# Kernel optimization log

Measured on AMD Instinct MI355X. Metric: run time of the kernel, lower is better.

## Reference

```python
"""Hybrid parallel-branch decoder layer (Griffin-style gated merge) with a causal
Conformer convolution branch and a causal LongNet-style dilated sliding-window
attention branch, both widened Mamba-style with a SiLU gate path, under adaLN
conditioning.

Inputs:
  x          (BATCH, SEQ, D_MODEL) float32   residual stream
  c          (BATCH, D_MODEL)      float32   per-sequence conditioning vector
  positions  (BATCH, SEQ)          int32     absolute token positions (rotary)
  per-layer parameters stacked over a leading DEPTH axis, plus final norm gain
Output:
  (BATCH, SEQ, D_MODEL)
"""
import jax, jax.numpy as jnp
from jax import lax
import numpy as np

D_MODEL = 1024
BATCH = 4
SEQ = 8192
DEPTH = 1

CONV_WIDTH = 1024
CONV_SIZE = 31
HEAD_DIM = 64
HEADS_PER_GROUP = 8
DILATION_GROUPS = ((128, 1), (512, 4), (2048, 16))
N_GROUPS = len(DILATION_GROUPS)
N_ATT_HEADS = N_GROUPS * HEADS_PER_GROUP
ATT_QKV = N_ATT_HEADS * HEAD_DIM
ATT_OUT = HEADS_PER_GROUP * HEAD_DIM
ROT_DIM = HEAD_DIM // 4
ROPE_THETA = 500000.0
BLOCK = 128
MAX_POS_OFFSET = 4096
EPS = 1e-6
NEG_INF = -1e30

IN_SPLITS = (CONV_WIDTH, CONV_WIDTH, CONV_WIDTH,
             ATT_QKV, ATT_QKV, ATT_QKV, ATT_OUT,
             D_MODEL, D_MODEL)
IN_COLS = sum(IN_SPLITS)


def _rmsnorm(x, g):
    xf = x.astype(jnp.float32)
    y = xf * lax.rsqrt(jnp.mean(xf * xf, axis=-1, keepdims=True) + EPS)
    return (y * g.astype(jnp.float32)).astype(x.dtype)


def _layernorm(x, g, b):
    xf = x.astype(jnp.float32)
    mu = jnp.mean(xf, axis=-1, keepdims=True)
    var = jnp.mean(jnp.square(xf - mu), axis=-1, keepdims=True)
    y = (xf - mu) * lax.rsqrt(var + EPS)
    return (y * g.astype(jnp.float32) + b.astype(jnp.float32)).astype(x.dtype)


def _partial_rope(t, positions):
    half = ROT_DIM // 2
    inv_freq = ROPE_THETA ** (-(jnp.arange(half, dtype=jnp.float32) * 2.0 / ROT_DIM))
    ang = positions.astype(jnp.float32)[..., None] * inv_freq
    cos = jnp.cos(ang)[:, :, None, :]
    sin = jnp.sin(ang)[:, :, None, :]
    tf = t.astype(jnp.float32)
    t1, t2 = tf[..., :half], tf[..., half:ROT_DIM]
    out = jnp.concatenate([t1 * cos - t2 * sin, t2 * cos + t1 * sin, tf[..., ROT_DIM:]], axis=-1)
    return out.astype(t.dtype)


def _dilated_window_group(q, k, v, window, dilation):
    """Causal dilated window attention: query t attends keys t, t-d, ..., t-window.
    q, k, v: (B, S, H, E). Keys are gathered by stride: the sequence is split into
    `dilation` residue subsequences, on which the pattern is a banded window of
    window//dilation steps, evaluated over 128-query blocks with one previous block.
    Returns normalised output (B,S,H,E), row max (B,S,H), softmax denominator (B,S,H)."""
    b, s, h, e = q.shape
    L = s // dilation
    w_sub = window // dilation
    nb = -(-L // BLOCK)
    lp = nb * BLOCK

    def to_sub(t):
        return t.reshape(b, L, dilation, h, e).transpose(0, 2, 3, 1, 4)

    qs, ks, vs = to_sub(q), to_sub(k), to_sub(v)
    qs = jnp.pad(qs, ((0, 0), (0, 0), (0, 0), (0, lp - L), (0, 0)))
    ks = jnp.pad(ks, ((0, 0), (0, 0), (0, 0), (BLOCK, lp - L), (0, 0)))
    vs = jnp.pad(vs, ((0, 0), (0, 0), (0, 0), (BLOCK, lp - L), (0, 0)))
    qb = qs.reshape(b, dilation, h, nb, BLOCK, e)

    def band(t):
        prev = t[:, :, :, :lp].reshape(b, dilation, h, nb, BLOCK, e)
        cur = t[:, :, :, BLOCK:].reshape(b, dilation, h, nb, BLOCK, e)
        return jnp.concatenate([prev, cur], axis=-2)

    kb, vb = band(ks), band(vs)
    scores = jnp.einsum('bdhnqe,bdhnke->bdhnqk', qb.astype(jnp.float32),
                        kb.astype(jnp.float32)) * (e ** -0.5)
    qi = jnp.arange(BLOCK)[:, None]
    kj = jnp.arange(2 * BLOCK)[None, :]
    dist = qi + BLOCK - kj
    key_idx = jnp.arange(nb)[:, None, None] * BLOCK - BLOCK + kj[None]
    mask = (dist >= 0) & (dist <= w_sub) & (key_idx >= 0)
    scores = jnp.where(mask, scores, NEG_INF)
    m = jnp.max(scores, axis=-1)
    p = jnp.exp(scores - m[..., None])
    den = jnp.sum(p, axis=-1)
    o = jnp.einsum('bdhnqk,bdhnke->bdhnqe', p, vb.astype(jnp.float32)) / den[..., None]

    def from_sub(t):
        tail = t.shape[5:]
        t = t.reshape((b, dilation, h, lp) + tail)[:, :, :, :L]
        t = jnp.moveaxis(t, 3, 1)
        return t.reshape((b, s, h) + tail)

    return from_sub(o), from_sub(m), from_sub(den)


def setup_inputs(seed: int = 0) -> dict:
    key = jax.random.key(seed)
    ks = jax.random.split(key, 16)
    f32 = jnp.float32
    x = jax.random.normal(ks[0], (BATCH, SEQ, D_MODEL), f32)
    c = jax.random.normal(ks[1], (BATCH, D_MODEL), f32)
    positions = (jnp.arange(SEQ, dtype=jnp.int32)[None, :]
                 + jax.random.randint(ks[2], (BATCH, 1), 0, MAX_POS_OFFSET, dtype=jnp.int32))
    norm_g = 1.0 + 0.05 * jax.random.normal(ks[3], (DEPTH, D_MODEL), f32)
    w_ada = 0.5 * D_MODEL ** -0.5 * jax.random.normal(ks[4], (DEPTH, D_MODEL, 3 * D_MODEL), f32)
    b_ada = 0.02 * jax.random.normal(ks[5], (DEPTH, 3 * D_MODEL), f32)
    w_in = D_MODEL ** -0.5 * jax.random.normal(ks[6], (DEPTH, D_MODEL, IN_COLS), f32)
    conv_w = CONV_SIZE ** -0.5 * jax.random.normal(ks[7], (DEPTH, CONV_SIZE, CONV_WIDTH), f32)
    conv_b = 0.02 * jax.random.normal(ks[8], (DEPTH, CONV_WIDTH), f32)
    conv_ln_g = 1.0 + 0.05 * jax.random.normal(ks[9], (DEPTH, CONV_WIDTH), f32)
    conv_ln_b = 0.02 * jax.random.normal(ks[10], (DEPTH, CONV_WIDTH), f32)
    w_conv_out = CONV_WIDTH ** -0.5 * jax.random.normal(ks[11], (DEPTH, CONV_WIDTH, D_MODEL), f32)
    w_att_out = ATT_OUT ** -0.5 * jax.random.normal(ks[12], (DEPTH, ATT_OUT, D_MODEL), f32)
    w_o = D_MODEL ** -0.5 * jax.random.normal(ks[13], (DEPTH, D_MODEL, D_MODEL), f32)
    final_g = 1.0 + 0.05 * jax.random.normal(ks[14], (D_MODEL,), f32)
    return {"x": x, "c": c, "positions": positions, "norm_g": norm_g,
            "w_ada": w_ada, "b_ada": b_ada, "w_in": w_in, "conv_w": conv_w,
            "conv_b": conv_b, "conv_ln_g": conv_ln_g, "conv_ln_b": conv_ln_b,
            "w_conv_out": w_conv_out, "w_att_out": w_att_out, "w_o": w_o,
            "final_g": final_g}


def reference(x, c, positions, norm_g, w_ada, b_ada, w_in, conv_w, conv_b, conv_ln_g,
              conv_ln_b, w_conv_out, w_att_out, w_o, final_g):
    b, s, _ = x.shape
    split_idx = np.cumsum(IN_SPLITS)[:-1].tolist()
    for layer in range(DEPTH):
        mod = c @ w_ada[layer] + b_ada[layer]
        shift, scale, gate = [t[:, None, :] for t in jnp.split(mod, 3, axis=-1)]
        h = _rmsnorm(x, norm_g[layer]) * (1.0 + scale) + shift

        proj = h @ w_in[layer]
        (glu_a, glu_b, z_conv, q, k, v, z_att, g_conv, g_att) = jnp.split(proj, split_idx, axis=-1)

        u = glu_a * jax.nn.sigmoid(glu_b)
        u = lax.conv_general_dilated(
            u, conv_w[layer][:, None, :].astype(u.dtype), window_strides=(1,),
            padding=[(CONV_SIZE - 1, 0)], dimension_numbers=('NWC', 'WIO', 'NWC'),
            feature_group_count=CONV_WIDTH) + conv_b[layer]
        u = jax.nn.silu(_layernorm(u, conv_ln_g[layer], conv_ln_b[layer]))
        y_conv = (u * jax.nn.silu(z_conv)) @ w_conv_out[layer]

        q = _partial_rope(q.reshape(b, s, N_ATT_HEADS, HEAD_DIM), positions)
        k = _partial_rope(k.reshape(b, s, N_ATT_HEADS, HEAD_DIM), positions)
        v = v.reshape(b, s, N_ATT_HEADS, HEAD_DIM)
        outs, maxes, dens = [], [], []
        for gi, (window, dilation) in enumerate(DILATION_GROUPS):
            sl = slice(gi * HEADS_PER_GROUP, (gi + 1) * HEADS_PER_GROUP)
            o_g, m_g, d_g = _dilated_window_group(q[:, :, sl], k[:, :, sl], v[:, :, sl],
                                                  window, dilation)
            outs.append(o_g); maxes.append(m_g); dens.append(d_g)
        m_all = jnp.maximum(jnp.maximum(maxes[0], maxes[1]), maxes[2])
        wts = [d_g * jnp.exp(m_g - m_all) for m_g, d_g in zip(maxes, dens)]
        w_sum = wts[0] + wts[1] + wts[2]
        att = (wts[0][..., None] * outs[0] + wts[1][..., None] * outs[1]
               + wts[2][..., None] * outs[2]) / w_sum[..., None]
        att = att.reshape(b, s, ATT_OUT).astype(x.dtype)
        y_att = (att * jax.nn.silu(z_att)) @ w_att_out[layer]

        merged = jax.nn.sigmoid(g_conv) * y_conv + jax.nn.sigmoid(g_att) * y_att
        x = x + gate * (merged @ w_o[layer])
    return _rmsnorm(x, final_g)
```

## Files before the change

kernel.hip:

```cpp
#include <hip/hip_runtime.h>
#include <hip/hip_cooperative_groups.h>
#include <cstdio>
#include <cstdint>
namespace cg = cooperative_groups;
#define LAS __attribute__((address_space(3)))
namespace pg8 {
#define PG8_LAS __attribute__((address_space(3)))
typedef unsigned short bf16_t;
typedef short bf16x8 __attribute__((ext_vector_type(8)));
typedef float f32x4 __attribute__((ext_vector_type(4)));
typedef unsigned u32x4 __attribute__((ext_vector_type(4)));
constexpr int BM = 256, BK = 64, HALF = 128, HTB = HALF * BK * 2  , STAGE_BYTES = 8 * HTB, NXCD = 8, WGM = 8;

__host__ __device__ __forceinline__ int lds_byte(int r, int c) { const int st = (r >> 4) * 2 + (c >> 5), rr = r & 15, cc = c & 31, ob = rr * 64 + cc * 2; return st * 1024 + (ob ^ (((ob >> 9) & 1) << 5)); }
__host__ __device__ __forceinline__ void stage_rc(int b, int& R, int& C) { const int st = b / 1024, sb = b % 1024, swz = sb ^ (((sb >> 9) & 1) << 5); R = (st >> 1) * 16 + swz / 64; C = (st & 1) * 32 + (swz % 64) / 2; }
__host__ __device__ __forceinline__ int perm32(int rho) { const int n = rho >> 4, i = rho & 15; return 8 * (i >> 2) + 4 * n + (i & 3); }

struct Unit { int pm, pn; };
struct Gemm { const bf16_t* A; const bf16_t* Bt; int M, N, K; };

struct StaticOrder {
    int nM, nN, nwg, G, c;
    __host__ __device__ void init(int M, int N, int G_, int c_) { nM = M / BM; nN = N / BM; nwg = nM * nN; G = G_; c = c_; }
    __host__ __device__ bool next(int i, Unit& u) const {
// ... 131 lines not shown
#define XB_TMO      128
#define XB_XCNT(j)  (256  + 64 * (j))
#define XB_XSUB(j)  (1280 + 64 * (j))
#define XB_XGEN(j)  (2304 + 64 * (j))
#define XB_TOP      3328
#define XB_TOPGEN   3392
#define XCD_BAR_WORDS 3456
#define XB_SPIN_CAP (1u << 18)

__device__ __forceinline__ unsigned xb_ld(unsigned* p)              { return __hip_atomic_load(p, __ATOMIC_RELAXED, __HIP_MEMORY_SCOPE_AGENT); }
__device__ __forceinline__ unsigned xb_add(unsigned* p, unsigned v) { return __hip_atomic_fetch_add(p, v, __ATOMIC_RELAXED, __HIP_MEMORY_SCOPE_AGENT); }
__device__ __forceinline__ unsigned xb_xcc_id() { return (unsigned)__builtin_amdgcn_s_getreg((3 << 11) | 20) & 0xFu; }
#define XB_SPIN(cond, bar) do { unsigned _sp = 0; while (cond) { __builtin_amdgcn_s_sleep(1); \
    if ((++_sp & 255u) == 0u) { if (xb_ld(&(bar)[XB_TMO])) break; if (_sp > XB_SPIN_CAP) { atomicAdd(&(bar)[XB_TMO], 1u); break; } } } } while (0)

struct XcdBarrier {
    unsigned* bar; unsigned x;
    volatile LAS unsigned* st;
};

__device__ __forceinline__ XcdBarrier xcd_barrier_post(unsigned* bar, volatile LAS unsigned* st) {
    XcdBarrier b; b.bar = bar; b.x = xb_xcc_id(); b.st = st;
    if (threadIdx.x == 0) (void)xb_add(&bar[XB_XCNT(b.x)], 1u);
    return b;
}
__device__ __forceinline__ void xcd_barrier_complete(unsigned* bar, unsigned x, unsigned& nloc, unsigned& nx) {
    const unsigned G = gridDim.x * gridDim.y * gridDim.z;
    unsigned sum, cnt, mine, sp = 0u;
    for (;;) {
        sum = 0u; cnt = 0u; mine = 0u;
#pragma unroll
        for (unsigned j = 0; j < 16; ++j) { const unsigned c = xb_ld(&bar[XB_XCNT(j)]); sum += c; cnt += (c > 0u) ? 1u : 0u; mine = (j == x) ? c : mine; }
        if (sum == G) break;
        __builtin_amdgcn_s_sleep(1);
        if ((++sp & 255u) == 0u) { if (xb_ld(&bar[XB_TMO])) break; if (sp > XB_SPIN_CAP) { atomicAdd(&bar[XB_TMO], 1u); break; } }
    }
    nloc = mine > 0u ? mine : 1u; nx = cnt > 0u ? cnt : 1u;
}

__device__ __forceinline__ void xcd_barrier(const XcdBarrier& b) {
    asm volatile("s_waitcnt vmcnt(0)" ::: "memory");
    __syncthreads();
    if (threadIdx.x == 0) {
        unsigned* bar = b.bar;
        __builtin_amdgcn_s_waitcnt(0);
        unsigned nloc = b.st[0], nx = b.st[1];
        if (nloc == 0u) { xcd_barrier_complete(bar, b.x, nloc, nx); b.st[0] = nloc; b.st[1] = nx; }
        const unsigned old = xb_add(&bar[XB_XSUB(b.x)], 1u);
        const unsigned gen = old / nloc;
        if (old + 1u == (gen + 1u) * nloc) {
            __builtin_amdgcn_fence(__ATOMIC_RELEASE, "agent");
            asm volatile("s_waitcnt vmcnt(0)" ::: "memory");
            const unsigned og = xb_add(&bar[XB_TOP], 1u);
            const unsigned tg = og / nx;
            if (og + 1u == (tg + 1u) * nx) xb_add(&bar[XB_TOPGEN], 1u);
            else XB_SPIN(xb_ld(&bar[XB_TOPGEN]) == tg, bar);
            __builtin_amdgcn_fence(__ATOMIC_ACQUIRE, "agent");
            xb_add(&bar[XB_XGEN(b.x)], 1u);
            asm volatile("s_waitcnt vmcnt(0)" ::: "memory");
        } else {
            XB_SPIN(xb_ld(&bar[XB_XGEN(b.x)]) == gen, bar);
            __builtin_amdgcn_fence(__ATOMIC_ACQUIRE, "agent");
            asm volatile("s_waitcnt vmcnt(0)" ::: "memory");
        }
    }
    __syncthreads();
}

typedef unsigned short bf16_t;
typedef short bf16x8 __attribute__((ext_vector_type(8)));
typedef short s16x4 __attribute__((ext_vector_type(4)));
typedef float f32x4 __attribute__((ext_vector_type(4)));
typedef unsigned u32x4 __attribute__((ext_vector_type(4)));
typedef unsigned u32x2 __attribute__((ext_vector_type(2)));
typedef float f32x2 __attribute__((ext_vector_type(2)));

constexpr int NB = 4, SEQ = 8192, DM = 1024, M = NB * SEQ, NIN = 10240, QP = 1536;
constexpr size_t MiB = 1u << 20;
constexpr size_t WS_BAR = 512 * 1024  , WS_MOD = 0, WS_CS = 1 * MiB, WS_SSQ = 3 * MiB, WS_LSE = 5 * MiB, WS_W1T = 8 * MiB, WS_WCO = 28 * MiB, WS_WAO = 30 * MiB, WS_WO = 31 * MiB,
                 WS_U = 36 * MiB, WS_ZC = 100 * MiB, WS_Q = 164 * MiB, WS_K = 260 * MiB, WS_V = 356 * MiB, WS_GA = 452 * MiB, WS_END = 484 * MiB;
constexpr size_t WS_MG = WS_U, WS_T = WS_K, WS_A2 = WS_V;
constexpr size_t DO_H = 0, DO_ZA = 64 * MiB, DO_GC = 96 * MiB;
constexpr int LDS_BYTES = 147456;
constexpr int REP_P0 = 1, REP_P1 = 1, REP_P3 = 1, REP_P4 = 1, REP_P5 = 1, REP_CONV = 1;
constexpr float QSCALE = 0.125f * 1.4426950408889634f;
constexpr float EPS = 1e-6f;

struct Params {
    const float *x, *c; const int* pos; const float *norm_g, *w_ada, *b_ada, *w_in, *conv_w, *conv_b, *ln_g, *ln_b, *w_co, *w_ao, *w_o, *final_g;
    float* out; unsigned char* ws;
    float f0, f1, f2, f3, f4, f5, f6, f7;
};

__device__ __forceinline__ unsigned pk2(float lo, float hi) { return pg8::cvt_pk_bf16(lo, hi); }
__device__ __forceinline__ float bflo(unsigned w) { return __uint_as_float(w << 16); }
__device__ __forceinline__ float bfhi(unsigned w) { return __uint_as_float(w & 0xffff0000u); }
__device__ __forceinline__ float sigm(float x) { return __builtin_amdgcn_rcpf(1.f + __expf(-x)); }
__device__ __forceinline__ float wave_sum(float v) {
#pragma unroll
    for (int o = 1; o < 64; o <<= 1) v += __shfl_xor(v, o);
    return v;
}
__device__ __forceinline__ u32x4 pack8(const f32x4 a, const f32x4 b) { u32x4 w; w.x = pk2(a[0], a[1]); w.y = pk2(a[2], a[3]); w.z = pk2(b[0], b[1]); w.w = pk2(b[2], b[3]); return w; }
__device__ __forceinline__ f32x4 sigm4(const f32x4 v) { return (f32x4){sigm(v[0]), sigm(v[1]), sigm(v[2]), sigm(v[3])}; }
__device__ __forceinline__ unsigned un8x4(const f32x4 s) {
    const unsigned a = (unsigned)(s[0] * 255.f + 0.5f), b = (unsigned)(s[1] * 255.f + 0.5f), c = (unsigned)(s[2] * 255.f + 0.5f), d = (unsigned)(s[3] * 255.f + 0.5f);
    return a | (b << 8) | (c << 16) | (d << 24);
}
__device__ __forceinline__ f32x4 deq8(unsigned w) { return (f32x4){(float)(w & 255u), (float)((w >> 8) & 255u), (float)((w >> 16) & 255u), (float)(w >> 24)} * (1.0f / 255.0f); }
__device__ __forceinline__ f32x4 bf4lo(unsigned w0, unsigned w1) { return (f32x4){bflo(w0), bfhi(w0), bflo(w1), bfhi(w1)}; }

__device__ __forceinline__ size_t qkv_off(int b, int g, int j, int t) { const int sh = 2 * g; return ((size_t)(((b * 3 + g) * 8 + j) * SEQ + ((t & ((1 << sh) - 1)) << (13 - sh)) + (t >> sh))) * 64; }

struct Epi1 {
    static constexpr bool PERM = true, AFTER_DRAIN = false;
    unsigned char *ws, *dout;
    __device__ __forceinline__ void operator()(const f32x4 (&acc)[2][2][4][2], const pg8::Unit& u, int wr, int wc, int fr, int fq) const {
        const int pn = u.pn, row0 = u.pm * 256 + wr * 64 + fr, cl = wc * 32 + 8 * fq;
        bf16_t* const U = (bf16_t*)(ws + WS_U); bf16_t* const ZC = (bf16_t*)(ws + WS_ZC); bf16_t* const Q = (bf16_t*)(ws + WS_Q); bf16_t* const K = (bf16_t*)(ws + WS_K); bf16_t* const V = (bf16_t*)(ws + WS_V);
        bf16_t* const ZA = (bf16_t*)(dout + DO_ZA); unsigned char* const GC8 = dout + DO_GC; unsigned char* const GA8 = ws + WS_GA; const float* const CS = (const float*)(ws + WS_CS);
        if (pn < 8) {
#pragma unroll
            for (int ai = 0; ai < 2; ++ai)
#pragma unroll
                for (int m = 0; m < 4; ++m) {
                    const size_t row = (size_t)(row0 + ai * 128 + m * 16);
                    const f32x4 a0 = acc[ai][0][m][0] * sigm4(acc[ai][1][m][0]), a1 = acc[ai][0][m][1] * sigm4(acc[ai][1][m][1]);
                    *(u32x4*)(U + row * 1024 + pn * 128 + cl) = pack8(a0, a1);
                }
        } else if (pn < 12 || pn == 30 || pn == 31) {
            bf16_t* base = pn < 12 ? ZC : ZA; const int pitch = pn < 12 ? 1024 : 512, col0 = (pn < 12 ? (pn - 8) : (pn - 30)) * 256 + cl;
#pragma unroll
            for (int ai = 0; ai < 2; ++ai)
#pragma unroll
                for (int m = 0; m < 4; ++m) {
                    const size_t row = (size_t)(row0 + ai * 128 + m * 16);
#pragma unroll
                    for (int bj = 0; bj < 2; ++bj) {
                        const f32x4 v0 = acc[ai][bj][m][0], v1 = acc[ai][bj][m][1];
                        *(u32x4*)(base + row * pitch + col0 + bj * 128) = pack8(v0 * sigm4(v0), v1 * sigm4(v1));
                    }
                }
        } else if (pn < 24) {
            const bool isq = pn < 18; bf16_t* base = isq ? Q : K; const int pl = pn - (isq ? 12 : 18), g = pl >> 1, dim0 = (wc & 1) * 32 + 8 * fq; const float sc = isq ? QSCALE : 1.0f;
            const bool rot = ((wc & 1) == 0) && (fq < 2);
#pragma unroll
            for (int ai = 0; ai < 2; ++ai)
#pragma unroll
                for (int m = 0; m < 4; ++m) {
                    const size_t row = (size_t)(row0 + ai * 128 + m * 16);
                    f32x4 cv = (f32x4){1.f, 1.f, 1.f, 1.f}, sv = (f32x4){0.f, 0.f, 0.f, 0.f};
                    if (rot) { cv = *(const f32x4*)(CS + row * 16 + 4 * fq); sv = *(const f32x4*)(CS + row * 16 + 8 + 4 * fq); }
#pragma unroll
                    for (int bj = 0; bj < 2; ++bj) {
                        const f32x4 v0 = acc[ai][bj][m][0], v1 = acc[ai][bj][m][1];
                        const f32x4 n0 = (v0 * cv - v1 * sv) * sc, n1 = (v1 * cv + v0 * sv) * sc;
                        *(u32x4*)(base + qkv_off((int)(row >> 13), g, (4 * pl + 2 * bj + (wc >> 1)) & 7, (int)(row & (SEQ - 1))) + dim0) = pack8(n0, n1);
                    }
                }
        } else if (pn < 30) {
            const int pl = pn - 24, g = pl >> 1, dim0 = (wc & 1) * 32 + 8 * fq;
#pragma unroll
            for (int ai = 0; ai < 2; ++ai)
#pragma unroll
                for (int m = 0; m < 4; ++m) {
                    const size_t row = (size_t)(row0 + ai * 128 + m * 16);
#pragma unroll
                    for (int bj = 0; bj < 2; ++bj) *(u32x4*)(V + qkv_off((int)(row >> 13), g, (4 * pl + 2 * bj + (wc >> 1)) & 7, (int)(row & (SEQ - 1))) + dim0) = pack8(acc[ai][bj][m][0], acc[ai][bj][m][1]);
                }
        } else {
            unsigned char* base = pn < 36 ? GC8 : GA8; const int col0 = (pn - (pn < 36 ? 32 : 36)) * 256 + cl;
#pragma unroll
            for (int ai = 0; ai < 2; ++ai)
#pragma unroll
                for (int m = 0; m < 4; ++m) {
                    const size_t row = (size_t)(row0 + ai * 128 + m * 16);
#pragma unroll
                    for (int bj = 0; bj < 2; ++bj) { u32x2 w; w.x = un8x4(sigm4(acc[ai][bj][m][0])); w.y = un8x4(sigm4(acc[ai][bj][m][1])); *(u32x2*)(base + row * 1024 + col0 + bj * 128) = w; }
                }
        }
    }
};
struct Epi3 {
    static constexpr bool PERM = true, AFTER_DRAIN = false;
    const unsigned char* GC8; bf16_t* T;
    __device__ __forceinline__ void operator()(const f32x4 (&acc)[2][2][4][2], const pg8::Unit& u, int wr, int wc, int fr, int fq) const {
        const int row0 = u.pm * 256 + wr * 64 + fr, col0 = u.pn * 256 + wc * 32 + 8 * fq;
#pragma unroll
        for (int ai = 0; ai < 2; ++ai)
#pragma unroll
            for (int m = 0; m < 4; ++m) {
                const size_t row = (size_t)(row0 + ai * 128 + m * 16);
#pragma unroll
                for (int bj = 0; bj < 2; ++bj) {
                    const u32x2 g = *(const u32x2*)(GC8 + row * 1024 + col0 + bj * 128);
                    *(u32x4*)(T + row * 1024 + col0 + bj * 128) = pack8(acc[ai][bj][m][0] * deq8(g.x), acc[ai][bj][m][1] * deq8(g.y));
                }
            }
    }
};
struct Epi4 {
    static constexpr bool PERM = true, AFTER_DRAIN = false;
    const unsigned char* GA8; const bf16_t* T; bf16_t* MG;
    __device__ __forceinline__ void operator()(const f32x4 (&acc)[2][2][4][2], const pg8::Unit& u, int wr, int wc, int fr, int fq) const {
        const int row0 = u.pm * 256 + wr * 64 + fr, col0 = u.pn * 256 + wc * 32 + 8 * fq;
#pragma unroll
        for (int ai = 0; ai < 2; ++ai)
#pragma unroll
            for (int m = 0; m < 4; ++m) {
                const size_t row = (size_t)(row0 + ai * 128 + m * 16);
#pragma unroll
                for (int bj = 0; bj < 2; ++bj) {
                    const u32x2 g = *(const u32x2*)(GA8 + row * 1024 + col0 + bj * 128);
                    const u32x4 t = *(const u32x4*)(T + row * 1024 + col0 + bj * 128);
                    *(u32x4*)(MG + row * 1024 + col0 + bj * 128) = pack8(bf4lo(t.x, t.y) + acc[ai][bj][m][0] * deq8(g.x), bf4lo(t.z, t.w) + acc[ai][bj][m][1] * deq8(g.y));
                }
            }
    }
};
struct Epi5 {
    static constexpr bool PERM = true, AFTER_DRAIN = false;
    const float* x; const float* MOD; float* out; float* SSQ;
    __device__ __forceinline__ void operator()(const f32x4 (&acc)[2][2][4][2], const pg8::Unit& u, int wr, int wc, int fr, int fq) const {
        const int row0 = u.pm * 256 + wr * 64 + fr, col0 = u.pn * 256 + wc * 32 + 8 * fq, b = u.pm >> 5;
        f32x4 gt[2][2];
#pragma unroll
        for (int bj = 0; bj < 2; ++bj) { gt[bj][0] = *(const f32x4*)(MOD + b * 3072 + 2048 + col0 + bj * 128); gt[bj][1] = *(const f32x4*)(MOD + b * 3072 + 2048 + col0 + bj * 128 + 4); }
#pragma unroll
        for (int ai = 0; ai < 2; ++ai)
#pragma unroll
            for (int m = 0; m < 4; ++m) {
                const size_t row = (size_t)(row0 + ai * 128 + m * 16);
                float ss = 0.f;
#pragma unroll
                for (int bj = 0; bj < 2; ++bj) {
                    const f32x4 xa = *(const f32x4*)(x + row * 1024 + col0 + bj * 128), xb = *(const f32x4*)(x + row * 1024 + col0 + bj * 128 + 4);
                    const f32x4 o0 = xa + gt[bj][0] * acc[ai][bj][m][0], o1 = xb + gt[bj][1] * acc[ai][bj][m][1];
                    *(f32x4*)(out + row * 1024 + col0 + bj * 128) = o0; *(f32x4*)(out + row * 1024 + col0 + bj * 128 + 4) = o1;
                    ss += (o0[0] * o0[0] + o0[1] * o0[1]) + (o0[2] * o0[2] + o0[3] * o0[3]) + (o1[0] * o1[0] + o1[1] * o1[1]) + (o1[2] * o1[2] + o1[3] * o1[3]);
                }
                ss += __shfl_xor(ss, 16); ss += __shfl_xor(ss, 32);
                if (fq == 0) SSQ[row * 16 + u.pn * 4 + wc] = ss;
            }
    }
};

__device__ __forceinline__ int src_col(int n) {
    const int tile = n >> 8, loc = n & 255;
    if (tile < 8) return (loc < 128) ? tile * 128 + loc : 1024 + tile * 128 + (loc - 128);
    if (tile >= 12 && tile < 24) { const int p = loc & 63; if (p < 16) return (n & ~63) + (p & 3) + ((p >> 2) & 1) * 8 + ((p >> 3) & 1) * 4; }
    return n;
}
template <bool PERMUTE>
__device__ __forceinline__ void transpose_item(const float* W, int K, int N, bf16_t* WT, LAS float* scr, int item, int lane) {
    const int nblk = N / 32, kb = item / nblk, nb = item % nblk, k0 = 64 * kb, n0 = 32 * nb;
    const int sn = PERMUTE ? src_col(n0 + (lane & 31)) : n0 + (lane & 31);
#pragma unroll 8
    for (int i = 0; i < 32; ++i) { const int kk = 2 * i + (lane >> 5); scr[kk * 33 + (lane & 31)] = W[(size_t)(k0 + kk) * N + sn]; }
    asm volatile("s_waitcnt lgkmcnt(0)" ::: "memory");
    const int c = lane & 7;
#pragma unroll
    for (int j = 0; j < 4; ++j) { const int n = (lane >> 3) + 8 * j; const LAS float* s = scr + (8 * c) * 33 + n;
        u32x4 o; o.x = pk2(s[0 * 33], s[1 * 33]); o.y = pk2(s[2 * 33], s[3 * 33]); o.z = pk2(s[4 * 33], s[5 * 33]); o.w = pk2(s[6 * 33], s[7 * 33]);
        *(u32x4*)(WT + (size_t)(n0 + n) * K + k0 + 8 * c) = o; }
    asm volatile("s_waitcnt lgkmcnt(0)" ::: "memory");
}

__device__ __forceinline__ void conv_oct(const f32x2 (&u)[38], const f32x2 (&w)[31], const f32x2 bias, LAS f32x2* acc) {
#pragma unroll
    for (int tt = 0; tt < 8; ++tt) {
        f32x2 a = bias;
#pragma unroll
        for (int k = 0; k < 31; ++k) a += w[k] * u[tt + k];
        acc[tt * 512] = a;
    }
}
__device__ __forceinline__ void conv_slide(f32x2 (&u)[38], const unsigned* up) {
    unsigned nw[8];
#pragma unroll
    for (int i = 0; i < 8; ++i) nw[i] = up[(long)i * 512];
#pragma unroll
    for (int i = 0; i < 30; ++i) u[i] = u[i + 8];
#pragma unroll
    for (int i = 0; i < 8; ++i) u[30 + i] = (f32x2){bflo(nw[i]), bfhi(nw[i])};
}
__device__ __forceinline__ void conv_item(const Params& p, LAS unsigned char* lds, int it, int tid) {
    const bf16_t* U = (const bf16_t*)(p.ws + WS_U); bf16_t* ZC = (bf16_t*)(p.ws + WS_ZC);
    const int row0 = it * 32, s0 = row0 & (SEQ - 1), c = 2 * tid;
    f32x2 w[31];
#pragma unroll
    for (int k = 0; k < 31; ++k) w[k] = *(const f32x2*)(p.conv_w + k * 1024 + c);
    const f32x2 bias = *(const f32x2*)(p.conv_b + c);
    const unsigned* up = (const unsigned*)(U + ((long)row0 - 30) * 1024 + c);
    f32x2 u[38];
    {
        unsigned raw[38];
#pragma unroll
        for (int s = 0; s < 30; ++s) raw[s] = 0u;
        if (s0 > 0) {
#pragma unroll
            for (int s = 0; s < 30; ++s) raw[s] = up[(long)s * 512];
        }
#pragma unroll
        for (int s = 30; s < 38; ++s) raw[s] = up[(long)s * 512];
#pragma unroll
        for (int s = 0; s < 38; ++s) u[s] = (f32x2){bflo(raw[s]), bfhi(raw[s])};
    }
    LAS f32x2* red = (LAS f32x2*)lds;
    LAS f32x2* stats = (LAS f32x2*)(lds + 131072);
    conv_oct(u, w, bias, red + tid);
    conv_slide(u, up + 38L * 512); conv_oct(u, w, bias, red + 8 * 512 + tid);
    conv_slide(u, up + 46L * 512); conv_oct(u, w, bias, red + 16 * 512 + tid);
    conv_slide(u, up + 54L * 512); conv_oct(u, w, bias, red + 24 * 512 + tid);
    __syncthreads();
    {
        const int t = tid >> 4, part = tid & 15; float s1 = 0.f, s2 = 0.f;
#pragma unroll 8
        for (int i = 0; i < 32; ++i) { const f32x2 v = red[t * 512 + part + 16 * i]; s1 += v.x + v.y; s2 += v.x * v.x + v.y * v.y; }
#pragma unroll
        for (int o = 1; o < 16; o <<= 1) { s1 += __shfl_xor(s1, o); s2 += __shfl_xor(s2, o); }
        if (part == 0) { const float mean = s1 * (1.f / 1024.f); const float var = fmaxf(s2 * (1.f / 1024.f) - mean * mean, 0.f); stats[t] = (f32x2){mean, 1.0f / sqrtf(var + EPS)}; }
    }
    __syncthreads();
    const f32x2 g2 = *(const f32x2*)(p.ln_g + c), b2 = *(const f32x2*)(p.ln_b + c);
    unsigned* zp = (unsigned*)(ZC + (size_t)row0 * 1024 + c);
#pragma unroll
    for (int t = 0; t < 32; ++t) {
        const f32x2 st = stats[t], av = red[t * 512 + tid];
        float y0 = (av.x - st.x) * st.y * g2.x + b2.x, y1 = (av.y - st.x) * st.y * g2.y + b2.y;
        y0 *= sigm(y0); y1 *= sigm(y1);
        const unsigned z = zp[(size_t)t * 512];
        zp[(size_t)t * 512] = pk2(y0 * bflo(z), y1 * bfhi(z));
    }
    __syncthreads();
}

typedef short v4i16_t __attribute__((ext_vector_type(4)));
__device__ __forceinline__ s16x4 vtr(const LAS unsigned char* p) { return __builtin_bit_cast(s16x4, __builtin_amdgcn_ds_read_tr16_b64_v4i16((LAS v4i16_t*)p)); }
constexpr int KV_ROWB = 160, LDS_VOFF = 256 * KV_ROWB;
struct AttnPre { u32x4 kv[8]; bf16x8 q0, q1; };
__device__ __forceinline__ void attn_decode(int idx, int& b, int& g, int& j, int& r, int& n, int& sh, size_t& sub) {
    const int q64 = idx & 63; int rest = idx >> 6; j = rest & 7; rest >>= 3; g = rest % 3; b = rest / 3;
    sh = 2 * g; r = q64 >> (6 - sh); n = q64 & ((64 >> sh) - 1);
    sub = ((size_t)(((b * 3 + g) * 8 + j) * SEQ) + ((size_t)r << (13 - sh))) * 64;
}
__device__ __forceinline__ void attn_prefetch(const Params& p, int idx, int tid, int lane, int w, AttnPre& R) {
    const bf16_t* Q = (const bf16_t*)(p.ws + WS_Q); const bf16_t* K = (const bf16_t*)(p.ws + WS_K); const bf16_t* V = (const bf16_t*)(p.ws + WS_V);
    int b, g, j, r, n, sh; size_t sub; attn_decode(idx, b, g, j, r, n, sh, sub);
    const int nprev = n > 0 ? n - 1 : n;
    const size_t rp = sub + (size_t)nprev * 8192 + tid * 8, rc = sub + (size_t)n * 8192 + tid * 8;
    R.kv[0] = *(const u32x4*)(K + rp); R.kv[1] = *(const u32x4*)(K + rp + 4096); R.kv[2] = *(const u32x4*)(K + rc); R.kv[3] = *(const u32x4*)(K + rc + 4096);
    R.kv[4] = *(const u32x4*)(V + rp); R.kv[5] = *(const u32x4*)(V + rp + 4096); R.kv[6] = *(const u32x4*)(V + rc); R.kv[7] = *(const u32x4*)(V + rc + 4096);
    const bf16_t* qptr = Q + sub + (size_t)(n * 128 + 16 * w + (lane & 15)) * 64 + 8 * (lane >> 4);
    R.q0 = *(const bf16x8*)(qptr); R.q1 = *(const bf16x8*)(qptr + 32);
}
__device__ __forceinline__ void attn_stage(LAS unsigned char* lds, int tid, const AttnPre& R) {
    LAS unsigned char* dp = lds + (tid >> 3) * KV_ROWB + (tid & 7) * 16; LAS unsigned char* dc = dp + 128 * KV_ROWB;
    *(LAS u32x4*)(dp) = R.kv[0]; *(LAS u32x4*)(dp + 64 * KV_ROWB) = R.kv[1]; *(LAS u32x4*)(dc) = R.kv[2]; *(LAS u32x4*)(dc + 64 * KV_ROWB) = R.kv[3];
    *(LAS u32x4*)(dp + LDS_VOFF) = R.kv[4]; *(LAS u32x4*)(dp + LDS_VOFF + 64 * KV_ROWB) = R.kv[5]; *(LAS u32x4*)(dc + LDS_VOFF) = R.kv[6]; *(LAS u32x4*)(dc + LDS_VOFF + 64 * KV_ROWB) = R.kv[7];
}
__device__ __forceinline__ void attn_compute(const Params& p, LAS unsigned char* lds, int idx, int lane, int w, const bf16x8 qf0, const bf16x8 qf1) {
    bf16_t* Q = (bf16_t*)(p.ws + WS_Q); float* LSE = (float*)(p.ws + WS_LSE);
    int b, g, j, r, n, sh; size_t sub; attn_decode(idx, b, g, j, r, n, sh, sub);
    const int d = 1 << sh;
    const int fr = lane & 15, fq = lane >> 4;
    const size_t qrow = (size_t)b * SEQ + (size_t)(n * 128 + 16 * w + fr) * d + r;
    bf16_t* qptr = Q + sub + (size_t)(n * 128 + 16 * w + fr) * 64;
    f32x4 s[9];
#pragma unroll
    for (int tp = 0; tp < 9; ++tp) {
        const LAS unsigned char* kb = lds + (16 * (w + tp) + fr) * KV_ROWB + fq * 16;
        const bf16x8 ka = *(const LAS bf16x8*)kb, kc = *(const LAS bf16x8*)(kb + 64);
        f32x4 z = (f32x4){0.f, 0.f, 0.f, 0.f};
        z = __builtin_amdgcn_mfma_f32_16x16x32_bf16(ka, qf0, z, 0, 0, 0);
        s[tp] = __builtin_amdgcn_mfma_f32_16x16x32_bf16(kc, qf1, z, 0, 0, 0);
    }
    const float NEG = -1e30f;
#pragma unroll
    for (int jj = 0; jj < 4; ++jj) { const int key = 4 * fq + jj; if (key < fr) s[0][jj] = NEG; if (key > fr) s[8][jj] = NEG; }
    if (n == 0) {
#pragma unroll
        for (int tp = 0; tp < 8; ++tp) if (w + tp < 8) s[tp] = (f32x4){NEG, NEG, NEG, NEG};
    }
    float mx = NEG;
#pragma unroll
    for (int tp = 0; tp < 9; ++tp) mx = fmaxf(fmaxf(mx, fmaxf(s[tp][0], s[tp][1])), fmaxf(s[tp][2], s[tp][3]));
    mx = fmaxf(mx, __shfl_xor(mx, 16)); mx = fmaxf(mx, __shfl_xor(mx, 32));
    float l = 0.f;
#pragma unroll
    for (int tp = 0; tp < 9; ++tp)
#pragma unroll
        for (int jj = 0; jj < 4; ++jj) { const float e = __builtin_amdgcn_exp2f(s[tp][jj] - mx); s[tp][jj] = e; l += e; }
    u32x4 pw[5];
#pragma unroll
    for (int kp = 0; kp < 4; ++kp) pw[kp] = pack8(s[2 * kp], s[2 * kp + 1]);
    pw[4] = pack8(s[8], (f32x4){0.f, 0.f, 0.f, 0.f});
    f32x4 ot[4];
#pragma unroll
    for (int dt = 0; dt < 4; ++dt) ot[dt] = (f32x4){0.f, 0.f, 0.f, 0.f};
    const LAS unsigned char* vbase = lds + LDS_VOFF + (16 * w + 4 * fq + (fr >> 2)) * KV_ROWB + (fr & 3) * 8;
#pragma unroll
    for (int kp = 0; kp < 5; ++kp)
#pragma unroll
        for (int dt = 0; dt < 4; ++dt) {
            const s16x4 lo = vtr(vbase + (2 * kp) * 16 * KV_ROWB + dt * 32);
            s16x4 hi = (s16x4){0, 0, 0, 0};
            if (kp < 4) hi = vtr(vbase + (2 * kp + 1) * 16 * KV_ROWB + dt * 32);
            const bf16x8 a = (bf16x8){lo[0], lo[1], lo[2], lo[3], hi[0], hi[1], hi[2], hi[3]};
            ot[dt] = __builtin_amdgcn_mfma_f32_16x16x32_bf16(a, __builtin_bit_cast(bf16x8, pw[kp]), ot[dt], 0, 0, 0);
        }
    l += __shfl_xor(l, 16); l += __shfl_xor(l, 32);
    const float inv = 1.0f / l;
#pragma unroll
    for (int dt = 0; dt < 4; ++dt) { u32x2 o; o.x = pk2(ot[dt][0] * inv, ot[dt][1] * inv); o.y = pk2(ot[dt][2] * inv, ot[dt][3] * inv); *(u32x2*)(qptr + 16 * dt + 4 * fq) = o; }
    if (fq == 0) LSE[((size_t)g * M + qrow) * 8 + j] = mx + __log2f(l);
}

__global__ void __launch_bounds__(512, 2) fwd_megakernel(Params p) {
    extern __shared__ __attribute__((aligned(16))) unsigned char lds_raw[];
    LAS unsigned char* lds = (LAS unsigned char*)lds_raw;
    cg::grid_group grid = cg::this_grid();
    int tid, lane, wave, gw;
#define RELANE() do { int t_ = threadIdx.x; asm volatile("" : "+v"(t_)); tid = t_; lane = tid & 63; wave = __builtin_amdgcn_readfirstlane(tid >> 6); gw = bid * 8 + wave; } while (0)
    const int G = gridDim.x, bid = blockIdx.x, NGW = G * 8;
    RELANE();
    unsigned char* ws = p.ws; unsigned char* dout = (unsigned char*)p.out;
    float* MOD = (float*)(ws + WS_MOD); float* CS = (float*)(ws + WS_CS); float* SSQ = (float*)(ws + WS_SSQ);
    bf16_t* W1T = (bf16_t*)(ws + WS_W1T); bf16_t* WCO = (bf16_t*)(ws + WS_WCO); bf16_t* WAO = (bf16_t*)(ws + WS_WAO); bf16_t* WO = (bf16_t*)(ws + WS_WO);
    bf16_t* H = (bf16_t*)(dout + DO_H); bf16_t* ZA = (bf16_t*)(dout + DO_ZA); unsigned char* GC8 = dout + DO_GC;
    unsigned* const barw = (unsigned*)(ws + WS_BAR);
    volatile LAS unsigned* const misc = (volatile LAS unsigned*)(lds + 131072 + 1024);
    if (tid == 0) { misc[0] = 0u; misc[1] = 0u; }
    if (bid == 0) for (int i = tid; i < XCD_BAR_WORDS; i += 512) barw[i] = 0u;
    __syncthreads();
    XcdBarrier xbar; xbar.bar = barw; xbar.x = 0; xbar.st = misc;
#define GSYNC() do { xcd_barrier(xbar); RELANE(); } while (0)

    for (int it = bid; it < 96; it += G) {
        const int n0 = it * 32, col = tid & 31, ks = tid >> 5;
        float a0 = 0.f, a1 = 0.f, a2 = 0.f, a3 = 0.f;
        const float* wp = p.w_ada + (size_t)(ks * 64) * 3072 + n0 + col; const float* cc = p.c + ks * 64;
#pragma unroll 8
        for (int k = 0; k < 64; ++k) { const float wv = wp[(size_t)k * 3072]; a0 += cc[k] * wv; a1 += cc[1024 + k] * wv; a2 += cc[2048 + k] * wv; a3 += cc[3072 + k] * wv; }
        LAS float* red = (LAS float*)lds;
        red[(ks * 4 + 0) * 32 + col] = a0; red[(ks * 4 + 1) * 32 + col] = a1; red[(ks * 4 + 2) * 32 + col] = a2; red[(ks * 4 + 3) * 32 + col] = a3;
        __syncthreads();
        if (tid < 128) { const int b = tid >> 5; float sum = p.b_ada[n0 + col];
#pragma unroll
            for (int k2 = 0; k2 < 16; ++k2) sum += red[(k2 * 4 + b) * 32 + col];
            MOD[b * 3072 + n0 + col] = sum; }
        __syncthreads();
    }
    {
        LAS float* scr = (LAS float*)(lds + wave * 16384);
        constexpr int I1 = 16 * 320, I2 = 16 * 32, I3 = 8 * 32, I4 = 16 * 32;
        for (int it = gw; it < I1 + I2 + I3 + I4; it += NGW) {
            int r = it;
            if (r < I1) { transpose_item<true>(p.w_in, 1024, NIN, W1T, scr, r, lane); continue; } r -= I1;
            if (r < I2) { transpose_item<false>(p.w_co, 1024, 1024, WCO, scr, r, lane); continue; } r -= I2;
            if (r < I3) { transpose_item<false>(p.w_ao, 512, 1024, WAO, scr, r, lane); continue; } r -= I3;
            transpose_item<false>(p.w_o, 1024, 1024, WO, scr, r, lane);
        }
    }
    for (int e = bid * 512 + tid; e < M * 8; e += G * 512) {
        const int row = e >> 3, i = e & 7;
        const float fi = i == 0 ? p.f0 : i == 1 ? p.f1 : i == 2 ? p.f2 : i == 3 ? p.f3 : i == 4 ? p.f4 : i == 5 ? p.f5 : i == 6 ? p.f6 : p.f7;
        const float ang = (float)p.pos[row] * fi;
        const double rev = (double)ang * 0.15915494309189535; const float frac = (float)(rev - __builtin_rint(rev));
        CS[row * 16 + i] = __builtin_amdgcn_cosf(frac); CS[row * 16 + 8 + i] = __builtin_amdgcn_sinf(frac);
    }
    grid.sync(); RELANE();
    xbar = xcd_barrier_post(barw, misc);

    for (int row = gw; row < M; row += NGW) {
        const f32x4* xr = (const f32x4*)(p.x + (size_t)row * 1024) + lane; f32x4 v[4]; float ss = 0.f;
#pragma unroll
        for (int jx = 0; jx < 4; ++jx) { v[jx] = xr[64 * jx]; ss += (v[jx][0] * v[jx][0] + v[jx][1] * v[jx][1]) + (v[jx][2] * v[jx][2] + v[jx][3] * v[jx][3]); }
        const float rstd = 1.0f / sqrtf(wave_sum(ss) * (1.f / 1024.f) + EPS);
        const float* mb = MOD + (row >> 13) * 3072;
#pragma unroll
        for (int jx = 0; jx < 4; ++jx) { const int col = 4 * lane + 256 * jx;
            const f32x4 gg = *(const f32x4*)(p.norm_g + col), scl = *(const f32x4*)(mb + 1024 + col), sft = *(const f32x4*)(mb + col);
            const f32x4 y = v[jx] * rstd * gg * (scl + 1.0f) + sft;
            u32x2 o; o.x = pk2(y[0], y[1]); o.y = pk2(y[2], y[3]); *(u32x2*)(H + (size_t)row * 1024 + col) = o; }
    }
    GSYNC();

    for (int rep = 0; rep < REP_P1; ++rep) {
        pg8::Gemm g{H, W1T, M, NIN, 1024}; pg8::StaticOrder S; S.init(M, NIN, G, bid);
        Epi1 E{ws, dout};
        pg8::gemm_phase<Epi1, pg8::StaticOrder, true, true>(lds, g, S, E);
    }
    GSYNC();

    for (int it = bid; it < 1024; it += G) conv_item(p, lds, it, tid);
    if (bid < 6144) {
        AttnPre R; attn_prefetch(p, bid, tid, lane, wave, R);
        for (int idx = bid; idx < 6144; idx += G) {
            __syncthreads();
            attn_stage(lds, tid, R); const bf16x8 qf0 = R.q0, qf1 = R.q1;
            __syncthreads();
            if (idx + G < 6144) attn_prefetch(p, idx + G, tid, lane, wave, R);
            attn_compute(p, lds, idx, lane, wave, qf0, qf1);
        }
    }
    GSYNC();

    for (int rep = 0; rep < REP_P3; ++rep) {
        const bf16_t* OG = (const bf16_t*)(ws + WS_Q); const float* LSE = (const float*)(ws + WS_LSE); bf16_t* A2 = (bf16_t*)(ws + WS_A2);
        for (int e = bid * 512 + tid; e < M * 64; e += G * 512) {
            const size_t row = (size_t)(e >> 6); const int jc = e & 63, j = jc >> 3;
            const float l0 = LSE[row * 8 + j], l1 = LSE[((size_t)M + row) * 8 + j], l2 = LSE[((size_t)2 * M + row) * 8 + j];
            const float mxl = fmaxf(l0, fmaxf(l1, l2));
            float w0 = __builtin_amdgcn_exp2f(l0 - mxl), w1 = __builtin_amdgcn_exp2f(l1 - mxl), w2 = __builtin_amdgcn_exp2f(l2 - mxl);
            const float inv = 1.0f / (w0 + w1 + w2); w0 *= inv; w1 *= inv; w2 *= inv;
            const int bb = (int)(row >> 13), tt = (int)(row & (SEQ - 1)), c8 = (jc & 7) * 8;
            const u32x4 o0 = *(const u32x4*)(OG + qkv_off(bb, 0, j, tt) + c8), o1 = *(const u32x4*)(OG + qkv_off(bb, 1, j, tt) + c8), o2 = *(const u32x4*)(OG + qkv_off(bb, 2, j, tt) + c8);
            const u32x4 za = *(const u32x4*)(ZA + row * 512 + jc * 8);
            u32x4 o;
#pragma unroll
            for (int q = 0; q < 4; ++q) {
                const float lo = (w0 * bflo(o0[q]) + w1 * bflo(o1[q]) + w2 * bflo(o2[q])) * bflo(za[q]);
                const float hi = (w0 * bfhi(o0[q]) + w1 * bfhi(o1[q]) + w2 * bfhi(o2[q])) * bfhi(za[q]);
                o[q] = pk2(lo, hi);
            }
            *(u32x4*)(A2 + row * 512 + jc * 8) = o;
        }
        pg8::Gemm g{(const bf16_t*)(ws + WS_ZC), WCO, M, 1024, 1024}; pg8::StaticOrder S; S.init(M, 1024, G, bid);
        Epi3 E{GC8, (bf16_t*)(ws + WS_T)};
        pg8::gemm_phase<Epi3, pg8::StaticOrder, true, true>(lds, g, S, E);
    }
    GSYNC();

    for (int rep = 0; rep < REP_P4; ++rep) {
        pg8::Gemm g{(const bf16_t*)(ws + WS_A2), WAO, M, 1024, 512}; pg8::StaticOrder S; S.init(M, 1024, G, bid);
        Epi4 E{ws + WS_GA, (const bf16_t*)(ws + WS_T), (bf16_t*)(ws + WS_MG)};
        pg8::gemm_phase<Epi4, pg8::StaticOrder, true, true>(lds, g, S, E);
    }
    GSYNC();

    for (int rep = 0; rep < REP_P5; ++rep) {
        pg8::Gemm g{(const bf16_t*)(ws + WS_MG), WO, M, 1024, 1024}; pg8::StaticOrder S; S.init(M, 1024, G, bid);
        Epi5 E{p.x, MOD, p.out, SSQ};
        pg8::gemm_phase<Epi5, pg8::StaticOrder, true, true>(lds, g, S, E);
    }
    GSYNC();

    for (int row = gw; row < M; row += NGW) {
        const float part = lane < 16 ? SSQ[(size_t)row * 16 + lane] : 0.f;
        const float rstd = 1.0f / sqrtf(wave_sum(part) * (1.f / 1024.f) + EPS);
        f32x4* orow = (f32x4*)(p.out + (size_t)row * 1024) + lane;
#pragma unroll
        for (int jx = 0; jx < 4; ++jx) { const f32x4 fg = *((const f32x4*)p.final_g + lane + 64 * jx); orow[64 * jx] = orow[64 * jx] * rstd * fg; }
    }
}

extern "C" void kernel_launch(void* const* d_in, const int* in_sizes, int n_in, void* d_out, int out_size, void* d_ws, size_t ws_size, hipStream_t stream) {
    static int grid = 0;
    if (grid == 0) {
        if (n_in != 15 || out_size != M * DM || ws_size < WS_END) { fprintf(stderr, "kernel_launch: unexpected sizes (n_in %d, out %d, ws %zu)\n", n_in, out_size, ws_size); grid = -1; return; }
        int dev = 0, cus = 0, per_cu = 0;
        (void)hipGetDevice(&dev); (void)hipDeviceGetAttribute(&cus, hipDeviceAttributeMultiprocessorCount, dev);
        (void)hipFuncSetAttribute((const void*)fwd_megakernel, hipFuncAttributeMaxDynamicSharedMemorySize, LDS_BYTES);
        if (hipOccupancyMaxActiveBlocksPerMultiprocessor(&per_cu, (const void*)fwd_megakernel, 512, LDS_BYTES) != hipSuccess || per_cu < 1) per_cu = 1;
        (void)hipGetLastError();
        grid = cus * per_cu;
    }
    if (grid < 0) return;
    Params p{};
    p.x = (const float*)d_in[0]; p.c = (const float*)d_in[1]; p.pos = (const int*)d_in[2]; p.norm_g = (const float*)d_in[3]; p.w_ada = (const float*)d_in[4]; p.b_ada = (const float*)d_in[5];
    p.w_in = (const float*)d_in[6]; p.conv_w = (const float*)d_in[7]; p.conv_b = (const float*)d_in[8]; p.ln_g = (const float*)d_in[9]; p.ln_b = (const float*)d_in[10];
    p.w_co = (const float*)d_in[11]; p.w_ao = (const float*)d_in[12]; p.w_o = (const float*)d_in[13]; p.final_g = (const float*)d_in[14];
    p.out = (float*)d_out; p.ws = (unsigned char*)d_ws;
    p.f0 = 1.0f; p.f1 = 1.939227432e-01f; p.f2 = 3.760603070e-02f; p.f3 = 7.292664610e-03f; p.f4 = 1.414213562e-03f; p.f5 = 2.742481884e-04f; p.f6 = 5.318295734e-05f; p.f7 = 1.031338525e-05f;
    void* args[] = {&p};
    const hipError_t e = hipLaunchCooperativeKernel((const void*)fwd_megakernel, dim3(grid), dim3(512), args, LDS_BYTES, stream);
    if (e != hipSuccess) fprintf(stderr, "cooperative launch failed: %s (grid %d)\n", hipGetErrorString(e), grid);
}
```

Baseline: 1.242 ms.

## Fuse final RMSNorm into output GEMM epilogue via cross-tile row-sum handshake

The output GEMM epilogue now keeps the residual-added tile in registers and writes per-row partial sums of squares to a global buffer. It bumps a per-row-block counter, spins until all four column tiles of that row block have reported, then applies the final RMSNorm scale and gain before storing. This removes the last grid barrier and the separate pass that re-read and re-wrote the whole fp32 output. The cost is an inter-workgroup spin wait that assumes all column tiles of a row block run concurrently, with a bounded timeout as a safety net. Repetition knobs for the conv and attention phases are also added, but they default to 1.

```diff
diff --git a/kernel.hip b/kernel.hip
--- a/kernel.hip
+++ b/kernel.hip
@@ -237,7 +237,7 @@
 constexpr size_t WS_MG = WS_U, WS_T = WS_K, WS_A2 = WS_V;
 constexpr size_t DO_H = 0, DO_ZA = 64 * MiB, DO_GC = 96 * MiB;
 constexpr int LDS_BYTES = 147456;
-constexpr int REP_P0 = 1, REP_P1 = 1, REP_P3 = 1, REP_P4 = 1, REP_P5 = 1, REP_CONV = 1;
+constexpr int REP_P0 = 1, REP_P1 = 1, REP_P3 = 1, REP_P4 = 1, REP_P5 = 1, REP_CONV = 1, REP_ATT = 1;
 constexpr float QSCALE = 0.125f * 1.4426950408889634f;
 constexpr float EPS = 1e-6f;
 
@@ -375,27 +375,65 @@
 };
 struct Epi5 {
     static constexpr bool PERM = true, AFTER_DRAIN = false;
-    const float* x; const float* MOD; float* out; float* SSQ;
-    __device__ __forceinline__ void operator()(const f32x4 (&acc)[2][2][4][2], const pg8::Unit& u, int wr, int wc, int fr, int fq) const {
-        const int row0 = u.pm * 256 + wr * 64 + fr, col0 = u.pn * 256 + wc * 32 + 8 * fq, b = u.pm >> 5;
-        f32x4 gt[2][2];
-#pragma unroll
-        for (int bj = 0; bj < 2; ++bj) { gt[bj][0] = *(const f32x4*)(MOD + b * 3072 + 2048 + col0 + bj * 128); gt[bj][1] = *(const f32x4*)(MOD + b * 3072 + 2048 + col0 + bj * 128 + 4); }
+    const float* x; const float* MOD; float* out; const float* fg; float* xbuf; unsigned* cnt; LAS unsigned char* xl;
+    __device__ __forceinline__ void operator()(const f32x4 (&acc_)[2][2][4][2], const pg8::Unit& u, int wr, int wc, int fr, int fq) const {
+        f32x4 (&acc)[2][2][4][2] = const_cast<f32x4 (&)[2][2][4][2]>(acc_);
+        const int row0 = u.pm * 256 + wr * 64 + fr, col0 = u.pn * 256 + wc * 32 + 8 * fq, b = u.pm >> 5, wid = wr * 4 + wc, tid = wid * 64 + fq * 16 + fr;
+        LAS float* P = (LAS float*)xl; LAS float* S = (LAS float*)(xl + 4096);
+        {
+            f32x4 gt[2][2];
+#pragma unroll
+            for (int bj = 0; bj < 2; ++bj) { gt[bj][0] = *(const f32x4*)(MOD + b * 3072 + 2048 + col0 + bj * 128); gt[bj][1] = *(const f32x4*)(MOD + b * 3072 + 2048 + col0 + bj * 128 + 4); }
+#pragma unroll
+            for (int ai = 0; ai < 2; ++ai)
+#pragma unroll
+                for (int m = 0; m < 4; ++m) {
+                    const size_t row = (size_t)(row0 + ai * 128 + m * 16);
+                    float ss = 0.f;
+#pragma unroll
+                    for (int bj = 0; bj < 2; ++bj) {
+                        const f32x4 xa = *(const f32x4*)(x + row * 1024 + col0 + bj * 128), xb = *(const f32x4*)(x + row * 1024 + col0 + bj * 128 + 4);
+                        const f32x4 o0 = xa + gt[bj][0] * acc[ai][bj][m][0], o1 = xb + gt[bj][1] * acc[ai][bj][m][1];
+                        acc[ai][bj][m][0] = o0; acc[ai][bj][m][1] = o1;
+                        ss += (o0[0] * o0[0] + o0[1] * o0[1]) + (o0[2] * o0[2] + o0[3] * o0[3]) + (o1[0] * o1[0] + o1[1] * o1[1]) + (o1[2] * o1[2] + o1[3] * o1[3]);
+                    }
+                    ss += __shfl_xor(ss, 16); ss += __shfl_xor(ss, 32);
+                    if (fq == 0) P[(ai * 128 + wr * 64 + m * 16 + fr) * 4 + wc] = ss;
+                }
+        }
+        asm volatile("s_waitcnt lgkmcnt(0)" ::: "memory"); __builtin_amdgcn_s_barrier(); asm volatile("" ::: "memory");
+        if (tid < 256) {
+            const float t = (P[tid * 4 + 0] + P[tid * 4 + 1]) + (P[tid * 4 + 2] + P[tid * 4 + 3]);
+            __hip_atomic_store(xbuf + ((size_t)(u.pm * 256 + tid) * 4 + u.pn), t, __ATOMIC_RELAXED, __HIP_MEMORY_SCOPE_AGENT);
+        }
+        asm volatile("s_waitcnt vmcnt(0)" ::: "memory");
+        if (wid < 4 && fq == 0 && fr == 0) __hip_atomic_fetch_add(cnt + 64 * u.pm, 1u, __ATOMIC_RELAXED, __HIP_MEMORY_SCOPE_AGENT);
+        if (wid == 0) {
+            unsigned sp = 0;
+            while ((unsigned)__builtin_amdgcn_readfirstlane(__hip_atomic_load(cnt + 64 * u.pm, __ATOMIC_RELAXED, __HIP_MEMORY_SCOPE_AGENT)) < 16u) { __builtin_amdgcn_s_sleep(2); if (++sp > (1u << 22)) break; }
+            __builtin_amdgcn_fence(__ATOMIC_ACQUIRE, "agent");
+        }
+        asm volatile("s_waitcnt vmcnt(0) lgkmcnt(0)" ::: "memory"); __builtin_amdgcn_s_barrier(); asm volatile("" ::: "memory");
+        if (tid < 256) {
+            const float* sl = xbuf + (size_t)(u.pm * 256 + tid) * 4;
+            const float t = (__hip_atomic_load(sl + 0, __ATOMIC_RELAXED, __HIP_MEMORY_SCOPE_AGENT) + __hip_atomic_load(sl + 1, __ATOMIC_RELAXED, __HIP_MEMORY_SCOPE_AGENT))
+                          + (__hip_atomic_load(sl + 2, __ATOMIC_RELAXED, __HIP_MEMORY_SCOPE_AGENT) + __hip_atomic_load(sl + 3, __ATOMIC_RELAXED, __HIP_MEMORY_SCOPE_AGENT));
+            S[tid] = 1.0f / sqrtf(t * (1.f / 1024.f) + EPS);
+        }
+        asm volatile("s_waitcnt vmcnt(0) lgkmcnt(0)" ::: "memory"); __builtin_amdgcn_s_barrier(); asm volatile("" ::: "memory");
+        f32x4 fv[2][2];
+#pragma unroll
+        for (int bj = 0; bj < 2; ++bj) { fv[bj][0] = *(const f32x4*)(fg + col0 + bj * 128); fv[bj][1] = *(const f32x4*)(fg + col0 + bj * 128 + 4); }
 #pragma unroll
         for (int ai = 0; ai < 2; ++ai)
 #pragma unroll
             for (int m = 0; m < 4; ++m) {
-                const size_t row = (size_t)(row0 + ai * 128 + m * 16);
-                float ss = 0.f;
+                const int rl = ai * 128 + wr * 64 + m * 16 + fr; const float sr = S[rl]; const size_t row = (size_t)(u.pm * 256 + rl);
 #pragma unroll
                 for (int bj = 0; bj < 2; ++bj) {
-                    const f32x4 xa = *(const f32x4*)(x + row * 1024 + col0 + bj * 128), xb = *(const f32x4*)(x + row * 1024 + col0 + bj * 128 + 4);
-                    const f32x4 o0 = xa + gt[bj][0] * acc[ai][bj][m][0], o1 = xb + gt[bj][1] * acc[ai][bj][m][1];
-                    *(f32x4*)(out + row * 1024 + col0 + bj * 128) = o0; *(f32x4*)(out + row * 1024 + col0 + bj * 128 + 4) = o1;
-                    ss += (o0[0] * o0[0] + o0[1] * o0[1]) + (o0[2] * o0[2] + o0[3] * o0[3]) + (o1[0] * o1[0] + o1[1] * o1[1]) + (o1[2] * o1[2] + o1[3] * o1[3]);
-                }
-                ss += __shfl_xor(ss, 16); ss += __shfl_xor(ss, 32);
-                if (fq == 0) SSQ[row * 16 + u.pn * 4 + wc] = ss;
+                    *(f32x4*)(out + row * 1024 + col0 + bj * 128) = acc[ai][bj][m][0] * sr * fv[bj][0];
+                    *(f32x4*)(out + row * 1024 + col0 + bj * 128 + 4) = acc[ai][bj][m][1] * sr * fv[bj][1];
+                }
             }
     }
 };
@@ -439,7 +477,7 @@
 #pragma unroll
     for (int i = 0; i < 8; ++i) u[30 + i] = (f32x2){bflo(nw[i]), bfhi(nw[i])};
 }
-__device__ __forceinline__ void conv_item(const Params& p, LAS unsigned char* lds, int it, int tid) {
+__device__ __forceinline__ void conv_item(const Params& p, LAS unsigned char* lds, int it, int tid, bool dummy = false) {
     const bf16_t* U = (const bf16_t*)(p.ws + WS_U); bf16_t* ZC = (bf16_t*)(p.ws + WS_ZC);
     const int row0 = it * 32, s0 = row0 & (SEQ - 1), c = 2 * tid;
     f32x2 w[31];
@@ -478,14 +516,14 @@
     }
     __syncthreads();
     const f32x2 g2 = *(const f32x2*)(p.ln_g + c), b2 = *(const f32x2*)(p.ln_b + c);
-    unsigned* zp = (unsigned*)(ZC + (size_t)row0 * 1024 + c);
+    unsigned* zp = (unsigned*)(ZC + (size_t)row0 * 1024 + c); unsigned* op = dummy ? (unsigned*)((bf16_t*)p.out + (size_t)row0 * 1024 + c) : zp;
 #pragma unroll
     for (int t = 0; t < 32; ++t) {
         const f32x2 st = stats[t], av = red[t * 512 + tid];
         float y0 = (av.x - st.x) * st.y * g2.x + b2.x, y1 = (av.y - st.x) * st.y * g2.y + b2.y;
         y0 *= sigm(y0); y1 *= sigm(y1);
         const unsigned z = zp[(size_t)t * 512];
-        zp[(size_t)t * 512] = pk2(y0 * bflo(z), y1 * bfhi(z));
+        op[(size_t)t * 512] = pk2(y0 * bflo(z), y1 * bfhi(z));
     }
     __syncthreads();
 }
@@ -586,7 +624,8 @@
     unsigned* const barw = (unsigned*)(ws + WS_BAR);
     volatile LAS unsigned* const misc = (volatile LAS unsigned*)(lds + 131072 + 1024);
     if (tid == 0) { misc[0] = 0u; misc[1] = 0u; }
-    if (bid == 0) for (int i = tid; i < XCD_BAR_WORDS; i += 512) barw[i] = 0u;
+    unsigned* const pcnt = (unsigned*)(ws + WS_BAR + 65536);
+    if (bid == 0) { for (int i = tid; i < XCD_BAR_WORDS; i += 512) barw[i] = 0u; for (int i = tid; i < 128 * 64; i += 512) pcnt[i] = 0u; }
     __syncthreads();
     XcdBarrier xbar; xbar.bar = barw; xbar.x = 0; xbar.st = misc;
 #define GSYNC() do { xcd_barrier(xbar); RELANE(); } while (0)
@@ -648,7 +687,7 @@
     }
     GSYNC();
 
-    for (int it = bid; it < 1024; it += G) conv_item(p, lds, it, tid);
+    for (int it = bid; it < 1024 * REP_CONV; it += G) conv_item(p, lds, it & 1023, tid, it < 1024 * (REP_CONV - 1));
     if (bid < 6144) {
         AttnPre R; attn_prefetch(p, bid, tid, lane, wave, R);
         for (int idx = bid; idx < 6144; idx += G) {
@@ -656,7 +695,7 @@
             attn_stage(lds, tid, R); const bf16x8 qf0 = R.q0, qf1 = R.q1;
             __syncthreads();
             if (idx + G < 6144) attn_prefetch(p, idx + G, tid, lane, wave, R);
-            attn_compute(p, lds, idx, lane, wave, qf0, qf1);
+            for (int rep = 0; rep < REP_ATT; ++rep) attn_compute(p, lds, idx, lane, wave, qf0, qf1);
         }
     }
     GSYNC();
@@ -696,17 +735,8 @@
 
     for (int rep = 0; rep < REP_P5; ++rep) {
         pg8::Gemm g{(const bf16_t*)(ws + WS_MG), WO, M, 1024, 1024}; pg8::StaticOrder S; S.init(M, 1024, G, bid);
-        Epi5 E{p.x, MOD, p.out, SSQ};
+        Epi5 E{p.x, MOD, p.out, p.final_g, SSQ, pcnt, lds + 131072 + 2048};
         pg8::gemm_phase<Epi5, pg8::StaticOrder, true, true>(lds, g, S, E);
-    }
-    GSYNC();
-
-    for (int row = gw; row < M; row += NGW) {
-        const float part = lane < 16 ? SSQ[(size_t)row * 16 + lane] : 0.f;
-        const float rstd = 1.0f / sqrtf(wave_sum(part) * (1.f / 1024.f) + EPS);
-        f32x4* orow = (f32x4*)(p.out + (size_t)row * 1024) + lane;
-#pragma unroll
-        for (int jx = 0; jx < 4; ++jx) { const f32x4 fg = *((const f32x4*)p.final_g + lane + 64 * jx); orow[64 * jx] = orow[64 * jx] * rstd * fg; }
     }
 }
 
```

New measurement: 1.188 ms. 1.04x faster.
